# Kernel tuning notes

Measured on AMD Instinct MI355X. Metric: run time of the kernel, lower is better.

The kernel has to match this reference:

```python
import jax, jax.numpy as jnp
from jax import lax

D_MODEL = 1024
BATCH = 4
SEQ = 8192
DEPTH = 2

N_MEM = 256
GRID_W = 64
EPS = 1e-6
Q_BLOCK = 128
NEG_INF = -1e30

D_FF = 2816

MLA_HEADS = 8
MLA_Q_LORA = 256
MLA_KV_LORA = 128
MLA_NOPE = 64
MLA_ROPE = 32
MLA_QK = MLA_NOPE + MLA_ROPE
MLA_V = 64
ROPE_THETA = 10000.0

SWA_HEADS = 4
SWA_KV_HEADS = 2
SWA_GROUP = SWA_HEADS // SWA_KV_HEADS
SWA_DH = 64
SWA_WINDOW = 128

NA_HEADS = 4
NA_DH = 64
NA_KR = 8
NA_KC = 16

MEM_HEADS = 4
MEM_DH = 64

MLA_IN = MLA_Q_LORA + MLA_KV_LORA + MLA_ROPE
SWA_IN = (SWA_HEADS + 2 * SWA_KV_HEADS) * SWA_DH
NA_IN = 3 * NA_HEADS * NA_DH
MIX_IN = MLA_IN + SWA_IN + NA_IN
MLA_OUT = MLA_HEADS * MLA_V
SWA_OUT = SWA_HEADS * SWA_DH
NA_OUT = NA_HEADS * NA_DH
MIX_WIDTH = MLA_OUT + SWA_OUT + NA_OUT


def rms_norm(x, g):
    xf = x.astype(jnp.float32)
    y = xf * lax.rsqrt(jnp.mean(xf * xf, axis=-1, keepdims=True) + EPS)
    return (y * g.astype(jnp.float32)).astype(x.dtype)


def softmax_f32(s, dtype):
    return jax.nn.softmax(s.astype(jnp.float32), axis=-1).astype(dtype)


def swiglu(x, w_in, w_out):
    g, u = jnp.split(x @ w_in, 2, axis=-1)
    return (jax.nn.silu(g) * u) @ w_out


def alibi_slopes(n):
    return 2.0 ** (-8.0 * jnp.arange(1, n + 1, dtype=jnp.float32) / n)


def rope_tables(S):
    inv = 1.0 / (ROPE_THETA ** (jnp.arange(0, MLA_ROPE, 2, dtype=jnp.float32) / MLA_ROPE))
    ang = jnp.arange(S, dtype=jnp.float32)[:, None] * inv[None, :]
    return jnp.cos(ang), jnp.sin(ang)


def apply_rope(x, cos, sin):
    x1, x2 = jnp.split(x, 2, axis=-1)
    c = cos[None, :, None, :].astype(x.dtype)
    s = sin[None, :, None, :].astype(x.dtype)
    return jnp.concatenate([x1 * c - x2 * s, x1 * s + x2 * c], axis=-1)


def mla_mixer(z, q_norm_g, w_uq, kv_norm_g, w_ukv, q_gain, k_gain):
    B, S, _ = z.shape
    cq, ckv, k_rope = jnp.split(z, [MLA_Q_LORA, MLA_Q_LORA + MLA_KV_LORA], axis=-1)
    q = (rms_norm(cq, q_norm_g) @ w_uq).reshape(B, S, MLA_HEADS, MLA_QK)
    kv = (rms_norm(ckv, kv_norm_g) @ w_ukv).reshape(B, S, MLA_HEADS, MLA_NOPE + MLA_V)
    k_nope, v = jnp.split(kv, [MLA_NOPE], axis=-1)
    k_rope = jnp.broadcast_to(k_rope[:, :, None, :], (B, S, MLA_HEADS, MLA_ROPE))
    k = jnp.concatenate([k_nope, k_rope], axis=-1)
    q = rms_norm(q, q_gain)
    k = rms_norm(k, k_gain)
    cos, sin = rope_tables(S)
    q = jnp.concatenate([q[..., :MLA_NOPE], apply_rope(q[..., MLA_NOPE:], cos, sin)], axis=-1)
    k = jnp.concatenate([k[..., :MLA_NOPE], apply_rope(k[..., MLA_NOPE:], cos, sin)], axis=-1)
    scale = MLA_QK ** -0.5
    nb = S // Q_BLOCK
    qb = q.reshape(B, nb, Q_BLOCK, MLA_HEADS, MLA_QK).transpose(1, 0, 2, 3, 4)

    def block(qi):
        s = jnp.einsum('bqhd,bkhd->bhqk', qi, k).astype(jnp.float32) * scale
        p = softmax_f32(s, v.dtype)
        return jnp.einsum('bhqk,bkhv->bqhv', p, v)

    o = lax.map(block, qb)
    return o.transpose(1, 0, 2, 3, 4).reshape(B, S, MLA_OUT)


def swa_mixer(z, q_gain, k_gain, sink):
    B, S, _ = z.shape
    q, k, v = jnp.split(z, [SWA_HEADS * SWA_DH, (SWA_HEADS + SWA_KV_HEADS) * SWA_DH], axis=-1)
    q = rms_norm(q.reshape(B, S, SWA_HEADS, SWA_DH), q_gain)
    k = rms_norm(k.reshape(B, S, SWA_KV_HEADS, SWA_DH), k_gain)
    v = v.reshape(B, S, SWA_KV_HEADS, SWA_DH)
    nb = S // Q_BLOCK
    qb = q.reshape(B, nb, Q_BLOCK, SWA_KV_HEADS, SWA_GROUP, SWA_DH)

    def band(t):
        tp = jnp.pad(t, ((0, 0), (Q_BLOCK, Q_BLOCK), (0, 0), (0, 0)))
        tp = tp.reshape(B, nb + 2, Q_BLOCK, SWA_KV_HEADS, SWA_DH)
        return jnp.concatenate([tp[:, :nb], tp[:, 1:nb + 1], tp[:, 2:]], axis=2)

    kb, vb = band(k), band(v)
    s = jnp.einsum('bnqhgd,bnkhd->bnhgqk', qb, kb).astype(jnp.float32) * (SWA_DH ** -0.5)
    qpos = jnp.arange(S, dtype=jnp.int32).reshape(nb, Q_BLOCK)
    kpos = jnp.arange(nb, dtype=jnp.int32)[:, None] * Q_BLOCK - Q_BLOCK + jnp.arange(3 * Q_BLOCK, dtype=jnp.int32)[None, :]
    dist = jnp.abs(qpos[:, :, None] - kpos[:, None, :])
    valid = (dist <= SWA_WINDOW) & (kpos[:, None, :] >= 0) & (kpos[:, None, :] < S)
    slopes = alibi_slopes(SWA_HEADS).reshape(SWA_KV_HEADS, SWA_GROUP)
    s = s - slopes[None, None, :, :, None, None] * dist.astype(jnp.float32)[None, :, None, None, :, :]
    s = jnp.where(valid[None, :, None, None, :, :], s, NEG_INF)
    sink_col = jnp.broadcast_to(
        sink.astype(jnp.float32).reshape(SWA_KV_HEADS, SWA_GROUP)[None, None, :, :, None, None],
        s.shape[:-1] + (1,))
    p = softmax_f32(jnp.concatenate([s, sink_col], axis=-1), v.dtype)[..., :-1]
    o = jnp.einsum('bnhgqk,bnkhd->bnqhgd', p, vb)
    return o.reshape(B, S, SWA_OUT)


def na_mixer(z, q_gain, k_gain, rel_bias):
    B, S, _ = z.shape
    rows = S // GRID_W
    kr = min(NA_KR, rows)
    q, k, v = jnp.split(z, 3, axis=-1)
    q = rms_norm(q.reshape(B, rows, GRID_W, NA_HEADS, NA_DH), q_gain)
    k = rms_norm(k.reshape(B, rows, GRID_W, NA_HEADS, NA_DH), k_gain)
    v = v.reshape(B, rows, GRID_W, NA_HEADS, NA_DH)
    cols = jnp.arange(GRID_W, dtype=jnp.int32)
    c0 = jnp.clip(cols - NA_KC // 2, 0, GRID_W - NA_KC)
    col_idx = c0[:, None] + jnp.arange(NA_KC, dtype=jnp.int32)[None, :]
    dc_idx = col_idx - cols[:, None] + (NA_KC - 1)
    scale = NA_DH ** -0.5

    def row_block(args):
        r, q_r = args
        r0 = jnp.clip(r - kr // 2, 0, rows - kr)
        k_rows = lax.dynamic_slice_in_dim(k, r0, kr, axis=1)
        v_rows = lax.dynamic_slice_in_dim(v, r0, kr, axis=1)
        k_win = k_rows[:, :, col_idx]
        v_win = v_rows[:, :, col_idx]
        s = jnp.einsum('bqhd,brqkhd->bhqrk', q_r, k_win).astype(jnp.float32) * scale
        dr_idx = r0 + jnp.arange(kr, dtype=jnp.int32) - r + (NA_KR - 1)
        bias = rel_bias[:, dr_idx][:, :, dc_idx]
        s = s + bias.transpose(0, 2, 1, 3).astype(jnp.float32)[None]
        p = softmax_f32(s.reshape(B, NA_HEADS, GRID_W, kr * NA_KC), v.dtype)
        p = p.reshape(B, NA_HEADS, GRID_W, kr, NA_KC)
        return jnp.einsum('bhqrk,brqkhd->bqhd', p, v_win)

    o = lax.map(row_block, (jnp.arange(rows, dtype=jnp.int32), q.transpose(1, 0, 2, 3, 4)))
    return o.transpose(1, 0, 2, 3, 4).reshape(B, S, NA_OUT)


def mem_xattn(h, mem, mem_g, w_q, w_kv, q_gain, k_gain, w_o):
    B, S, _ = h.shape
    M = mem.shape[1]
    m = rms_norm(mem, mem_g)
    q = rms_norm((h @ w_q).reshape(B, S, MEM_HEADS, MEM_DH), q_gain)
    kv = (m @ w_kv).reshape(B, M, 2, MEM_HEADS, MEM_DH)
    k = rms_norm(kv[:, :, 0], k_gain)
    v = kv[:, :, 1]
    s = jnp.einsum('bshd,bmhd->bhsm', q, k).astype(jnp.float32) * (MEM_DH ** -0.5)
    p = softmax_f32(s, v.dtype)
    o = jnp.einsum('bhsm,bmhd->bshd', p, v).reshape(B, S, MEM_HEADS * MEM_DH)
    return o @ w_o


def setup_inputs(seed: int = 0) -> dict:
    key = jax.random.key(seed)
    ks = iter(jax.random.split(key, 40))
    L = DEPTH

    def w(shape, fan_in):
        return jax.random.normal(next(ks), shape, jnp.float32) * (fan_in ** -0.5)

    def gain(shape):
        return 1.0 + 0.02 * jax.random.normal(next(ks), shape, jnp.float32)

    return {
        "x": jax.random.normal(next(ks), (BATCH, SEQ, D_MODEL), jnp.float32),
        "mem": jax.random.normal(next(ks), (BATCH, N_MEM, D_MODEL), jnp.float32),
        "ffn1_norm": gain((L, D_MODEL)),
        "ffn1_w_in": w((L, D_MODEL, 2 * D_FF), D_MODEL),
        "ffn1_w_out": w((L, D_FF, D_MODEL), D_FF),
        "mix_norm": gain((L, D_MODEL)),
        "w_mix_in": w((L, D_MODEL, MIX_IN), D_MODEL),
        "mla_q_norm": gain((L, MLA_Q_LORA)),
        "mla_w_uq": w((L, MLA_Q_LORA, MLA_HEADS * MLA_QK), MLA_Q_LORA),
        "mla_kv_norm": gain((L, MLA_KV_LORA)),
        "mla_w_ukv": w((L, MLA_KV_LORA, MLA_HEADS * (MLA_NOPE + MLA_V)), MLA_KV_LORA),
        "mla_q_gain": gain((L, MLA_QK)),
        "mla_k_gain": gain((L, MLA_QK)),
        "swa_q_gain": gain((L, SWA_DH)),
        "swa_k_gain": gain((L, SWA_DH)),
        "swa_sink": 0.5 * jax.random.normal(next(ks), (L, SWA_HEADS), jnp.float32),
        "na_q_gain": gain((L, NA_DH)),
        "na_k_gain": gain((L, NA_DH)),
        "na_rel_bias": 0.1 * jax.random.normal(next(ks), (L, NA_HEADS, 2 * NA_KR - 1, 2 * NA_KC - 1), jnp.float32),
        "grp_out_gain": gain((L, MIX_WIDTH)),
        "w_mix_out": w((L, MIX_WIDTH, D_MODEL), MIX_WIDTH),
        "mem_norm_x": gain((L, D_MODEL)),
        "mem_norm_m": gain((L, D_MODEL)),
        "mem_w_q": w((L, D_MODEL, MEM_HEADS * MEM_DH), D_MODEL),
        "mem_w_kv": w((L, D_MODEL, 2 * MEM_HEADS * MEM_DH), D_MODEL),
        "mem_q_gain": gain((L, MEM_DH)),
        "mem_k_gain": gain((L, MEM_DH)),
        "mem_w_o": w((L, MEM_HEADS * MEM_DH, D_MODEL), MEM_HEADS * MEM_DH),
        "ffn2_norm": gain((L, D_MODEL)),
        "ffn2_w_in": w((L, D_MODEL, 2 * D_FF), D_MODEL),
        "ffn2_w_out": w((L, D_FF, D_MODEL), D_FF),
        "block_norm": gain((L, D_MODEL)),
    }


# ... rest of the reference not shown
```

## Files before the change

kernel.hip:

```cpp
#include <hip/hip_runtime.h>
#include <hip/hip_cooperative_groups.h>
#include <cstdio>
#include <cstdint>
namespace cg = cooperative_groups;

#ifndef MK_PER_PHASE
#define MK_PER_PHASE 0
#endif

#ifndef PHMASK
#define PHMASK 0xffff
#endif
#define LAS __attribute__((address_space(3)))
#define DI __device__ __forceinline__
typedef unsigned short bf16_t;
typedef short bf16x8 __attribute__((ext_vector_type(8)));
typedef short s16x4 __attribute__((ext_vector_type(4)));
typedef float f32x2 __attribute__((ext_vector_type(2)));
typedef float f32x4 __attribute__((ext_vector_type(4)));
typedef float f32x16 __attribute__((ext_vector_type(16)));
typedef unsigned u32x2 __attribute__((ext_vector_type(2)));
typedef unsigned u32x4 __attribute__((ext_vector_type(4)));
typedef __bf16 bf16x2_t __attribute__((ext_vector_type(2)));

// ... 45 lines not shown
    int nM, nN, nwg, G, c;
    DI void init(int M_, int N_, int G_, int c_) { nM = M_ / BM; nN = N_ / BM; nwg = nM * nN; G = G_; c = c_; }
    DI bool next(int i, Unit& u) const {
        const long L = (long)i * G + c; if (L >= nwg) return false;
        int wgid = (int)L; { const int q = nwg / NXCD, r = nwg % NXCD, xcd = wgid % NXCD, off = wgid / NXCD; wgid = (xcd < r ? xcd * (q + 1) : r * (q + 1) + (xcd - r) * q) + off; }
        const int nig = WGM * nN, gid = wgid / nig, fm = gid * WGM, gsz = (nM - fm) < WGM ? (nM - fm) : WGM;
        u.pm = fm + ((wgid % nig) % gsz); u.pn = (wgid % nig) / gsz; return true;
    }
};

DI float rstd_from16(const float* SS, size_t row, int fq) {
    const f32x4 v = *(const f32x4*)(SS + row * 16 + 4 * fq); float s = (v.x + v.y) + (v.z + v.w);
    s += __shfl_xor(s, 16); s += __shfl_xor(s, 32); return rsqrtf(s * (1.0f / 1024.0f) + EPS);
}
struct EpiSwiGLU {
    static constexpr bool PERM = true;
    bf16_t* H; const float* SS;
    DI void operator()(const f32x4 (&acc)[2][2][4][2], const Unit& u, int wr, int wc, int fr, int fq) const {
        const int col0 = u.pn * 128 + wc * 32 + 8 * fq;
#pragma unroll
        for (int ai = 0; ai < 2; ++ai)
#pragma unroll
            for (int m = 0; m < 4; ++m) {
                const size_t row = (size_t)u.pm * BM + ai * HALF + wr * 64 + m * 16 + fr;
                const float rs = rstd_from16(SS, row, fq);
                float hv[8];
#pragma unroll
                for (int n = 0; n < 2; ++n)
#pragma unroll
                    for (int e = 0; e < 4; ++e) {
                        const float g = acc[ai][0][m][n][e] * rs, uu = acc[ai][1][m][n][e] * rs;
                        const float sg = g * __builtin_amdgcn_rcpf(1.0f + __builtin_amdgcn_exp2f(-g * LOG2E));
                        hv[n * 4 + e] = sg * uu;
                    }
                *(u32x4*)(H + row * DFF + col0) = pack8(hv);
            }
    }
};
struct EpiResid {
    static constexpr bool PERM = true;
    bf16_t* xb; float* SS; float alpha;
    DI void operator()(const f32x4 (&acc)[2][2][4][2], const Unit& u, int wr, int wc, int fr, int fq) const {
        const int col0 = u.pn * BM + wc * 32 + 8 * fq;
#pragma unroll
        for (int ai = 0; ai < 2; ++ai) {
            u32x4 pre[4][2];
#pragma unroll
            for (int m = 0; m < 4; ++m)
#pragma unroll
                for (int bj = 0; bj < 2; ++bj)
                    pre[m][bj] = *(const u32x4*)(xb + ((size_t)u.pm * BM + ai * HALF + wr * 64 + m * 16 + fr) * DM + col0 + bj * HALF);
#pragma unroll
            for (int m = 0; m < 4; ++m) {
                const size_t row = (size_t)u.pm * BM + ai * HALF + wr * 64 + m * 16 + fr;
                float ss = 0.f;
#pragma unroll
                for (int bj = 0; bj < 2; ++bj) {
                    float v[8]; unpack8(pre[m][bj], v);
#pragma unroll
                    for (int n = 0; n < 2; ++n)
#pragma unroll
                        for (int e = 0; e < 4; ++e) { v[n * 4 + e] += acc[ai][bj][m][n][e] * alpha; ss += v[n * 4 + e] * v[n * 4 + e]; }
                    *(u32x4*)(xb + row * DM + col0 + bj * HALF) = pack8(v);
                }
                ss += __shfl_xor(ss, 16); ss += __shfl_xor(ss, 32);
                if (fq == 0) SS[row * 16 + u.pn * 4 + wc] = ss;
            }
        }
    }
};
template <int MODE> struct EpiScale {
    static constexpr bool PERM = true;
    bf16_t* O; int ldc; const float* ssrc; float* part;
    DI void operator()(const f32x4 (&acc)[2][2][4][2], const Unit& u, int wr, int wc, int fr, int fq) const {
        const int col0 = u.pn * BM + wc * 32 + 8 * fq;
#pragma unroll
        for (int ai = 0; ai < 2; ++ai)
#pragma unroll
            for (int m = 0; m < 4; ++m) {
                const size_t row = (size_t)u.pm * BM + ai * HALF + wr * 64 + m * 16 + fr;
                float rs = 1.0f;
                if constexpr (MODE == 1) rs = rstd_from16(ssrc, row, fq);
                if constexpr (MODE == 2) { const f32x2 v = *(const f32x2*)(ssrc + row * 16 + 2 * fq); float s = v.x + v.y; s += __shfl_xor(s, 16); s += __shfl_xor(s, 32); rs = rsqrtf(s * (1.0f / 256.0f) + EPS); }
                if constexpr (MODE == 3) { float s = ssrc[row * 16 + 8 + fq]; s += __shfl_xor(s, 16); s += __shfl_xor(s, 32); rs = rsqrtf(s * (1.0f / 128.0f) + EPS); }
#pragma unroll
                for (int bj = 0; bj < 2; ++bj) {
                    float v[8]; float ss = 0.f;
// ... 43 lines not shown
        for (int b = 0; b < 2; ++b)
#pragma unroll
            for (int m = 0; m < 4; ++m)
#pragma unroll
                for (int n = 0; n < 2; ++n) acc[a][b][m][n] = (f32x4){0.f, 0.f, 0.f, 0.f};
    bf16x8 At[4][2], B0[2][2], B1[2][2];
    const char* cA = (const char*)g.A + (size_t)cur.pm * tstepA; const char* cB = (const char*)g.Bt + (size_t)cur.pn * tstepB;
    PG8_STAGE(PG8_SB(0, 0), cB, voffB); PG8_STAGE(PG8_SB(0, 1), cB + hstepB, voffB); PG8_STAGE(PG8_SA(0, 0), cA, voffA); PG8_STAGE(PG8_SA(0, 1), cA + hstepA, voffA);
    if (wr == 1) PG8_BAR;
    PG8_WAIT_V(2); PG8_BAR;
    PG8_STAGE(PG8_SB(1, 0), cB + kstep, voffB); PG8_STAGE(PG8_SA(1, 0), cA + kstep, voffA); PG8_STAGE(PG8_SB(1, 1), cB + hstepB + kstep, voffB);
    PG8_WAIT_V(6); PG8_BAR;
    for (;;) {
        const bool has_next = S.next(ui + 1, nxt);
        const char* nA = has_next ? (const char*)g.A + (size_t)nxt.pm * tstepA : cA; const char* nB = has_next ? (const char*)g.Bt + (size_t)nxt.pn * tstepB : cB;
        for (int t = 0; t < nt; t += 2) {
            const bool last = (t == nt - 2);
            const char* a1 = cA + (size_t)(t + 1) * kstep;
            const char* a2 = last ? nA : cA + (size_t)(t + 2) * kstep; const char* b2 = last ? nB : cB + (size_t)(t + 2) * kstep;
            const char* a3 = a2 + kstep; const char* b3 = b2 + kstep;
            PG8_LDB(B0, 0, 0); PG8_LDB(B1, 0, 1); PG8_SCHED; PG8_LDA(At, 0, 0); PG8_STAGE(PG8_SA(1, 1), a1 + hstepA, voffA);
            PG8_WAIT_V(8); PG8_WAIT_L(0); PG8_BAR; PG8_MMA(0, 0, At, B0); PG8_MMA(0, 1, At, B1); PG8_BAR; PG8_SCHED;
            PG8_LDA(At, 0, 1); PG8_STAGE(PG8_SB(0, 0), b2, voffB); PG8_STAGE(PG8_SB(0, 1), b2 + hstepB, voffB); PG8_STAGE(PG8_SA(0, 0), a2, voffA);
            PG8_WAIT_V(8); PG8_WAIT_L(0); PG8_BAR; PG8_MMA(1, 0, At, B0); PG8_MMA(1, 1, At, B1); PG8_BAR; PG8_SCHED;
            PG8_LDB(B0, 1, 0); PG8_LDB(B1, 1, 1); PG8_SCHED; PG8_LDA(At, 1, 0); PG8_STAGE(PG8_SA(0, 1), a2 + hstepA, voffA);
            PG8_WAIT_V(8); PG8_WAIT_L(0); PG8_BAR; PG8_MMA(0, 0, At, B0); PG8_MMA(0, 1, At, B1); PG8_BAR; PG8_SCHED;
            PG8_LDA(At, 1, 1); PG8_STAGE(PG8_SB(1, 0), b3, voffB); PG8_STAGE(PG8_SB(1, 1), b3 + hstepB, voffB); PG8_STAGE(PG8_SA(1, 0), a3, voffA);
            PG8_WAIT_V(8); PG8_WAIT_L(0); PG8_BAR; PG8_MMA(1, 0, At, B0); PG8_MMA(1, 1, At, B1); PG8_BAR; PG8_SCHED;
        }
        if (wr == 0) PG8_BAR;
        E(acc, cur, wr, wc, fr, fq);
        if (!has_next) break;
#pragma unroll
        for (int a = 0; a < 2; ++a)
#pragma unroll
            for (int b = 0; b < 2; ++b)
#pragma unroll
                for (int m = 0; m < 4; ++m)
#pragma unroll
                    for (int n = 0; n < 2; ++n) acc[a][b][m][n] = (f32x4){0.f, 0.f, 0.f, 0.f};
        cur = nxt; cA = nA; cB = nB; ++ui;
        if (wr == 1) PG8_BAR;
    }
    PG8_WAIT_V(0);
// ... 7 lines not shown
#undef PG8_WAIT_V
#undef PG8_WAIT_L
#undef PG8_BAR
#undef PG8_SCHED
}
}

#define LDS_BAR() asm volatile("s_waitcnt lgkmcnt(0)\n\ts_barrier" ::: "memory")
enum { AT_MLA = 0, AT_SWA = 1, AT_NA = 2, AT_MEM = 3 };
struct AttnP {
    const bf16_t* Q; int ldq; int qoff;
    const bf16_t* K; const bf16_t* V;
    bf16_t* O; int ldo; int ooff;
    const float* qg; const float* kg;
    const float* sink; const float* relb;
};
DI float max3f(float a, float b, float c) { float r; asm("v_max3_f32 %0, %1, %2, %3" : "=v"(r) : "v"(a), "v"(b), "v"(c)); return r; }
DI int crow(int r, int hi) { return (r & 3) + 8 * (r >> 2) + 4 * hi; }
DI s16x4 vtr(LAS const unsigned char* p) { typedef short v4i16_t __attribute__((ext_vector_type(4))); return __builtin_bit_cast(s16x4, __builtin_amdgcn_ds_read_tr16_b64_v4i16((LAS v4i16_t*)p)); }

template <int T>
DI void attn_unit(const AttnP& P, const int b, const int h, const int qb, LAS unsigned char* lds) {
    constexpr int DQK = (T == AT_MLA) ? 96 : 64, NS = DQK / 16, KS = DQK * 2 + 16, VS = 192, KBUF = 64 * KS, VBUF = 64 * VS, KCH = DQK / 8;
    constexpr int KOFF = 0, VOFF = 2 * 13312, BOFF = VOFF + 2 * VBUF;
    int tid = threadIdx.x; asm volatile("" : "+v"(tid));
    const int lane = tid & 63, wid = __builtin_amdgcn_readfirstlane(tid >> 6), r32 = lane & 31, hi = lane >> 5;
    const int q0 = qb * 256, qpos = q0 + 32 * wid + r32;
    const size_t qrow = (size_t)b * SEQ + qpos;
    int nt, kbase0; int na_r = 0, na_r0w = 0, na_kr0 = 0;
    if constexpr (T == AT_MLA) { nt = SEQ / 64; kbase0 = 0; }
// ... 94 lines not shown
                p0 = __builtin_amdgcn_mfma_f32_32x32x16_bf16(k0, qf[s], p0, 0, 0, 0);
                p1 = __builtin_amdgcn_mfma_f32_32x32x16_bf16(k1, qf[s], p1, 0, 0, 0);
            }
            if constexpr (T == AT_SWA) {
#pragma unroll
                for (int r = 0; r < 16; ++r) {
                    const int kp0 = kb0 + crow(r, hi), kp1 = kp0 + 32;
                    const int d0 = abs(qpos - kp0), d1 = abs(qpos - kp1);
                    p0[r] = (d0 <= 128 && kp0 >= 0 && kp0 < SEQ) ? p0[r] - slope2 * (float)d0 : -1e30f;
                    p1[r] = (d1 <= 128 && kp1 >= 0 && kp1 < SEQ) ? p1[r] - slope2 * (float)d1 : -1e30f;
                }
            }
            if constexpr (T == AT_NA) {
                const int dr = (na_kr0 + t) - na_r + 7;
                const LAS float* bt = (const LAS float*)(lds + BOFF) + dr * 31 + 15 - na_c;
                const LAS unsigned char* vb = lds + VOFF + (t & 1) * VBUF + vfo;
#define NA_EL(PX, r, KO) do { const int kc_ = crow(r, hi) + (KO); const bool ok_ = (unsigned)(kc_ - na_c0) < 16u; const float b_ = bt[ok_ ? kc_ : na_c]; PX[r] = ok_ ? PX[r] + b_ : -1e30f; } while (0)
#define NA_PV(s_, PA) do { const s16x4 a0 = vtr(vb + (16 * (s_)) * VS), a1 = vtr(vb + (16 * (s_) + 8) * VS), c0 = vtr(vb + (16 * (s_)) * VS + 64), c1 = vtr(vb + (16 * (s_) + 8) * VS + 64); \
                    const bf16x8 v0 = __builtin_shufflevector(a0, a1, 0, 1, 2, 3, 4, 5, 6, 7), v1 = __builtin_shufflevector(c0, c1, 0, 1, 2, 3, 4, 5, 6, 7); \
                    o0 = __builtin_amdgcn_mfma_f32_32x32x16_bf16(v0, PA, o0, 0, 0, 0); o1 = __builtin_amdgcn_mfma_f32_32x32x16_bf16(v1, PA, o1, 0, 0, 0); } while (0)
                const bool lo_half = ((wid & 1) == 0);
                float mx = -1e30f;
                if (lo_half) {
#pragma unroll
                    for (int r = 0; r < 16; ++r) { NA_EL(p0, r, 0); mx = fmaxf(mx, p0[r]); }
#pragma unroll
                    for (int r = 0; r < 4; ++r) { NA_EL(p1, r, 32); mx = fmaxf(mx, p1[r]); }
                } else {
#pragma unroll
                    for (int r = 12; r < 16; ++r) { NA_EL(p0, r, 0); mx = fmaxf(mx, p0[r]); }
#pragma unroll
                    for (int r = 0; r < 16; ++r) { NA_EL(p1, r, 32); mx = fmaxf(mx, p1[r]); }
                }
                mx = fmaxf(mx, __shfl_xor(mx, 32));
                const float mn = fmaxf(fmaxf(m_run, mx), -1e20f);
                const float alpha = __builtin_amdgcn_exp2f(m_run - mn);
                m_run = mn; l_run *= alpha;
                if (__any(alpha != 1.0f)) {
#pragma unroll
                    for (int r = 0; r < 16; ++r) { o0[r] *= alpha; o1[r] *= alpha; }
                }
                float ps = 0.f; u32x4 w;
                if (lo_half) {
#pragma unroll
                    for (int r = 0; r < 16; ++r) { p0[r] = __builtin_amdgcn_exp2f(p0[r] - mn); ps += p0[r]; }
#pragma unroll
                    for (int r = 0; r < 4; ++r) { p1[r] = __builtin_amdgcn_exp2f(p1[r] - mn); ps += p1[r]; }
                    w.x = pk2(p0[0], p0[1]); w.y = pk2(p0[2], p0[3]); w.z = pk2(p0[4], p0[5]); w.w = pk2(p0[6], p0[7]); const bf16x8 q0_ = __builtin_bit_cast(bf16x8, w);
                    w.x = pk2(p0[8], p0[9]); w.y = pk2(p0[10], p0[11]); w.z = pk2(p0[12], p0[13]); w.w = pk2(p0[14], p0[15]); const bf16x8 q1_ = __builtin_bit_cast(bf16x8, w);
                    w.x = pk2(p1[0], p1[1]); w.y = pk2(p1[2], p1[3]); w.z = 0u; w.w = 0u; const bf16x8 q2_ = __builtin_bit_cast(bf16x8, w);
                    NA_PV(0, q0_); NA_PV(1, q1_); NA_PV(2, q2_);
                } else {
#pragma unroll
                    for (int r = 12; r < 16; ++r) { p0[r] = __builtin_amdgcn_exp2f(p0[r] - mn); ps += p0[r]; }
#pragma unroll
                    for (int r = 0; r < 16; ++r) { p1[r] = __builtin_amdgcn_exp2f(p1[r] - mn); ps += p1[r]; }
                    w.x = 0u; w.y = 0u; w.z = pk2(p0[12], p0[13]); w.w = pk2(p0[14], p0[15]); const bf16x8 q1_ = __builtin_bit_cast(bf16x8, w);
                    w.x = pk2(p1[0], p1[1]); w.y = pk2(p1[2], p1[3]); w.z = pk2(p1[4], p1[5]); w.w = pk2(p1[6], p1[7]); const bf16x8 q2_ = __builtin_bit_cast(bf16x8, w);
                    w.x = pk2(p1[8], p1[9]); w.y = pk2(p1[10], p1[11]); w.z = pk2(p1[12], p1[13]); w.w = pk2(p1[14], p1[15]); const bf16x8 q3_ = __builtin_bit_cast(bf16x8, w);
                    NA_PV(1, q1_); NA_PV(2, q2_); NA_PV(3, q3_);
                }
                l_run += ps;
#undef NA_EL
#undef NA_PV
            } else {
            float mx = fmaxf(p0[0], p1[0]);
#pragma unroll
            for (int r = 1; r < 16; ++r) mx = fmaxf(mx, fmaxf(p0[r], p1[r]));
            mx = fmaxf(mx, __shfl_xor(mx, 32));
            const float mn = fmaxf(fmaxf(m_run, mx), -1e20f);
            const float alpha = __builtin_amdgcn_exp2f(m_run - mn);
            m_run = mn; l_run *= alpha;
            if (__any(alpha != 1.0f)) {
#pragma unroll
                for (int r = 0; r < 16; ++r) { o0[r] *= alpha; o1[r] *= alpha; }
            }
            float ps = 0.f;
#pragma unroll
            for (int r = 0; r < 16; ++r) { p0[r] = __builtin_amdgcn_exp2f(p0[r] - mn); p1[r] = __builtin_amdgcn_exp2f(p1[r] - mn); ps += p0[r] + p1[r]; }
            l_run += ps;
            bf16x8 pa[4];
            { u32x4 w;
              w.x = pk2(p0[0], p0[1]); w.y = pk2(p0[2], p0[3]); w.z = pk2(p0[4], p0[5]); w.w = pk2(p0[6], p0[7]); pa[0] = __builtin_bit_cast(bf16x8, w);
              w.x = pk2(p0[8], p0[9]); w.y = pk2(p0[10], p0[11]); w.z = pk2(p0[12], p0[13]); w.w = pk2(p0[14], p0[15]); pa[1] = __builtin_bit_cast(bf16x8, w);
              w.x = pk2(p1[0], p1[1]); w.y = pk2(p1[2], p1[3]); w.z = pk2(p1[4], p1[5]); w.w = pk2(p1[6], p1[7]); pa[2] = __builtin_bit_cast(bf16x8, w);
              w.x = pk2(p1[8], p1[9]); w.y = pk2(p1[10], p1[11]); w.z = pk2(p1[12], p1[13]); w.w = pk2(p1[14], p1[15]); pa[3] = __builtin_bit_cast(bf16x8, w); }
            const LAS unsigned char* vb = lds + VOFF + (t & 1) * VBUF + vfo;
#pragma unroll
            for (int s = 0; s < 4; ++s) {
                const s16x4 a0 = vtr(vb + (16 * s) * VS), a1 = vtr(vb + (16 * s + 8) * VS), c0 = vtr(vb + (16 * s) * VS + 64), c1 = vtr(vb + (16 * s + 8) * VS + 64);
                const bf16x8 v0 = __builtin_shufflevector(a0, a1, 0, 1, 2, 3, 4, 5, 6, 7), v1 = __builtin_shufflevector(c0, c1, 0, 1, 2, 3, 4, 5, 6, 7);
                o0 = __builtin_amdgcn_mfma_f32_32x32x16_bf16(v0, pa[s], o0, 0, 0, 0);
                o1 = __builtin_amdgcn_mfma_f32_32x32x16_bf16(v1, pa[s], o1, 0, 0, 0);
            }
            }
        }
        if (more) AT_STORE((t + 1) & 1);
        LDS_BAR();
    }
#undef AT_LOAD
#undef AT_STORE
    float l_tot = l_run + __shfl_xor(l_run, 32);
    if constexpr (T == AT_SWA) l_tot += __builtin_amdgcn_exp2f(P.sink[h] * LOG2E - m_run);
    const float inv = 1.0f / l_tot;
    bf16_t* dst = P.O + qrow * P.ldo + P.ooff + h * 64 + 4 * hi;
#pragma unroll
    for (int g = 0; g < 4; ++g) {
        u32x2 w0, w1;
        w0.x = pk2(o0[4 * g] * inv, o0[4 * g + 1] * inv); w0.y = pk2(o0[4 * g + 2] * inv, o0[4 * g + 3] * inv);
        w1.x = pk2(o1[4 * g] * inv, o1[4 * g + 1] * inv); w1.y = pk2(o1[4 * g + 2] * inv, o1[4 * g + 3] * inv);
        *(u32x2*)(dst + 8 * g) = w0; *(u32x2*)(dst + 32 + 8 * g) = w1;
    }
}


DI void mla_unit(const AttnP& P, const int b, const int h, const int qb, LAS unsigned char* lds) {
    constexpr int DQK = 96, NS = 6, KS = 208, VS = 192, KBUF = 64 * KS, VBUF = 64 * VS, NT = SEQ / 64;
    constexpr int KOFF = 0, VOFF = 3 * KBUF;
    int tid = threadIdx.x; asm volatile("" : "+v"(tid));
// ... 117 lines not shown
#undef ML_PTRS
#undef ML_MFMA_FULL
#undef ML_MFMA_FIRST
#undef ML_MFMA_LAST
#undef ML_LOAD
#undef ML_STORE
#undef ML_SB
#undef ML_NOPS
#undef ML_LSUM
#undef ML_VLD
#undef ML_KLD
#undef ML_PVM
#undef ML_QKM
#undef ML_SOFTMAX
    const float inv = 1.0f / o2[0];
    bf16_t* dst = P.O + qrow * P.ldo + P.ooff + h * 64 + 4 * hi;
#pragma unroll
    for (int g = 0; g < 4; ++g) {
        u32x2 w0, w1;
        w0.x = pk2(o0[4 * g] * inv, o0[4 * g + 1] * inv); w0.y = pk2(o0[4 * g + 2] * inv, o0[4 * g + 3] * inv);
        w1.x = pk2(o1[4 * g] * inv, o1[4 * g + 1] * inv); w1.y = pk2(o1[4 * g + 2] * inv, o1[4 * g + 3] * inv);
        *(u32x2*)(dst + 8 * g) = w0; *(u32x2*)(dst + 32 + 8 * g) = w1;
    }
}


DI void glds16(const void* gsrc, unsigned lds_dst) { unsigned keep;
    asm volatile("s_mov_b32 %0, m0\n\ts_mov_b32 m0, %2\n\ts_nop 0\n\tglobal_load_lds_dwordx4 %1, off\n\ts_mov_b32 m0, %0" : "=&s"(keep) : "v"(gsrc), "s"(lds_dst) : "memory"); }
DI void mla_unit_fast(const AttnP& P, const int b, const int h, const int qb, LAS unsigned char* lds) {
    constexpr int DQK = 96, NS = 6, KS = 208, VS = 192, KBUF = 64 * KS, VBUF = 64 * VS, SLOT = KBUF + VBUF, NT = SEQ / 64;
// ... 89 lines not shown
        MF_VLD(fc_, 0); MF_VLD(fd_, 1); MF_VLD(fa_, 2); MF_VLD(fb_, 3);
        MF_SMX(pB0, 0, pa0); MF_SMX(pB0, 8, pa1); MF_SMX(pB1, 0, pa2); MF_SMX(pB1, 8, pa3);
        MF_PVM(fc_, pa0); MF_PVM(fd_, pa1); MF_PVM(fa_, pa2); MF_PVM(fb_, pa3);
        LDS_BAR();
    }
#undef MF_DMA
#undef MF_SB
#undef MF_VLD
#undef MF_KLD
#undef MF_PVM
#undef MF_QKM
#undef MF_SMX
#undef MF_LAND
#undef MF_ITER
    const float inv = 1.0f / (l_run + __shfl_xor(l_run, 32));
    bf16_t* dst = P.O + qrow * P.ldo + P.ooff + h * 64 + 4 * hi;
#pragma unroll
    for (int g = 0; g < 4; ++g) {
        u32x2 w0, w1;
        w0.x = pk2(o0[4 * g] * inv, o0[4 * g + 1] * inv); w0.y = pk2(o0[4 * g + 2] * inv, o0[4 * g + 3] * inv);
        w1.x = pk2(o1[4 * g] * inv, o1[4 * g + 1] * inv); w1.y = pk2(o1[4 * g + 2] * inv, o1[4 * g + 3] * inv);
        *(u32x2*)(dst + 8 * g) = w0; *(u32x2*)(dst + 32 + 8 * g) = w1;
    }
}

DI void wprep_item(const float* W, int K, int N, const float* gain, bf16_t* WT, int mapmode, LAS float* scr, int item, int lane) {
    const int nblk = N / 32, kb = item / nblk, nb = item % nblk, k0 = 64 * kb, n0 = 32 * nb;
    int row0 = n0;
    if (mapmode == 1) { const int j = (n0 < DFF) ? n0 : n0 - DFF; row0 = 256 * (j / 128) + (j % 128) + ((n0 < DFF) ? 0 : 128); }
    if (mapmode == 2) row0 = (n0 < 416) ? n0 : n0 + 96;
// ... 206 lines not shown
                        float o0[8], o1[8];
#pragma unroll
                        for (int j = 0; j < 8; ++j) { o0[j] = f[j] * rs * kgain[sub * 16 + j]; o1[j] = f[8 + j] * rs * kgain[sub * 16 + 8 + j]; }
                        *(u32x4*)(kdst + sub * 16) = pack8(o0); *(u32x4*)(kdst + sub * 16 + 8) = pack8(o1);
                    } else {
                        const int i0 = 4 * (sub - 4); float y1[4], y2[4];
#pragma unroll
                        for (int j = 0; j < 4; ++j) { float c, sn; rope_cs(s, i0 + j, c, sn);
                            const float aa = x1[j] * rs * kgain[64 + i0 + j], bb2 = x2[j] * rs * kgain[80 + i0 + j];
                            y1[j] = aa * c - bb2 * sn; y2[j] = aa * sn + bb2 * c; }
                        u32x2 w; w.x = pk2(y1[0], y1[1]); w.y = pk2(y1[2], y1[3]); *(u32x2*)(kdst + 64 + i0) = w;
                        w.x = pk2(y2[0], y2[1]); w.y = pk2(y2[2], y2[3]); *(u32x2*)(kdst + 80 + i0) = w;
                    }
                }
            } else if (sp == 5) { if (!(PHMASK & 64)) continue;
                { AttnP P{QR, 768, 0, KF, KVR, OB, 1024, 0, a.in[11] + l * 96, nullptr, nullptr, nullptr};
                  const float* qgp = a.in[11] + l * 96; const float* kgp = a.in[12] + l * 96;
                  float gq = fmaxf(fabsf(qgp[lane]), (lane < 32) ? fabsf(qgp[64 + lane]) : 0.f), gk = fmaxf(fabsf(kgp[lane]), (lane < 32) ? fabsf(kgp[64 + lane]) : 0.f);
#pragma unroll
                  for (int o = 1; o < 64; o <<= 1) { gq = fmaxf(gq, __shfl_xor(gq, o)); gk = fmaxf(gk, __shfl_xor(gk, o)); }
                  const float Bnd = 9.797958971f * LOG2E * 1.02f * gq * gk;
                  if (G == 256 && Bnd <= 20.0f) {
                      for (int i = 0; i < 4; ++i) { const int bh = (vcu >> 5) * 4 + i, qb = vcu & 31; mla_unit_fast(P, bh >> 3, bh & 7, qb, lds); }
                  } else if (G == 256) {
                      for (int i = 0; i < 4; ++i) { const int bh = (vcu >> 5) * 4 + i, qb = vcu & 31; mla_unit(P, bh >> 3, bh & 7, qb, lds); }
                  } else {
                      for (int U = vcu; U < 1024; U += G) { const int bh = (U & 255) >> 3, qb = (U & 7) | ((U >> 8) << 3); mla_unit(P, bh >> 3, bh & 7, qb, lds); }
                  } }
#ifndef ONLY_MLA
                { AttnP P{Z, ZW, 512, Z + 768, Z + 896, OB, 1024, 512, a.in[13] + l * 64, a.in[14] + l * 64, a.in[15] + l * 4, nullptr};
                  for (int U = vcu; U < 512; U += G) attn_unit<AT_SWA>(P, U >> 7, (U >> 5) & 3, U & 31, lds); }
                { AttnP P{Z, ZW, 1024, Z + 1280, Z + 1536, OB, 1024, 768, a.in[16] + l * 64, a.in[17] + l * 64, nullptr, a.in[18] + (size_t)l * 4 * 465};
                  for (int U = vcu; U < 512; U += G) attn_unit<AT_NA>(P, U >> 7, (U >> 5) & 3, U & 31, lds); }
#endif
            } else if (sp == 6) { if (!(PHMASK & 128)) continue;
                for (int m = gw; m < M; m += 4 * NGW) {
                    u32x4 w[4][2];
#pragma unroll
                    for (int r = 0; r < 4; ++r) { const int mr = (m + r * NGW < M) ? m + r * NGW : m; const bf16_t* orow = OB + (size_t)mr * 1024 + lane * 16;
                        w[r][0] = *(const u32x4*)orow; w[r][1] = *(const u32x4*)(orow + 8); }
#pragma unroll
                    for (int r = 0; r < 4; ++r) { if (r > 0 && m + r * NGW >= M) continue; const int mr = m + r * NGW; bf16_t* orow = OB + (size_t)mr * 1024 + lane * 16;
                        float t0[8], t1[8]; unpack8(w[r][0], t0); unpack8(w[r][1], t1); float ss = 0.f;
#pragma unroll
                        for (int j = 0; j < 8; ++j) ss += t0[j] * t0[j] + t1[j] * t1[j];
                        ss += __shfl_xor(ss, 1); ss += __shfl_xor(ss, 2); ss += __shfl_xor(ss, 4); ss += __shfl_xor(ss, 8);
                        const float so = __shfl_xor(ss, 16);
                        if (lane < 32) ss += so;
                        const float rs = rsqrtf(ss * ((lane < 32) ? (1.0f / 512.0f) : (1.0f / 256.0f)) + EPS);
#pragma unroll
                        for (int j = 0; j < 8; ++j) { t0[j] *= rs; t1[j] *= rs; }
                        *(u32x4*)orow = pack8(t0); *(u32x4*)(orow + 8) = pack8(t1); }
                }
            } else if (sp == 7) { if (!(PHMASK & 256)) continue;
                pg8::Gemm g{OB, wl + WO_MO, M, 1024, 1024, 1024, 1024}; SO.init(M, 1024, G, bx);
                pg8::EpiResid E{XB, SS, 1.0f};
                pg8::gemm_phase(lds, g, SO, E);
            } else if (sp == 8) { if (!(PHMASK & 512)) continue;
                pg8::Gemm g{XB, wl + WO_MQ, M, 256, 1024, 1024, 1024}; SO.init(M, 256, G, bx);
                pg8::EpiScale<1> E{QM, 256, SS, nullptr};
                pg8::gemm_phase(lds, g, SO, E);
            } else if (sp == 9) { if (!(PHMASK & 1024)) continue;
                const bf16_t* mkv = MKV + (size_t)l * BATCH * NMEM * 512;
                AttnP P{QM, 256, 0, mkv, mkv, OM, 256, 0, a.in[25] + l * 64, a.in[26] + l * 64, nullptr, nullptr};
                for (int U = vcu; U < 512; U += G) attn_unit<AT_MEM>(P, U >> 7, (U >> 5) & 3, U & 31, lds);
            } else if (sp == 10) { if (!(PHMASK & 2048)) continue;
                pg8::Gemm g{OM, wl + WO_MOUT, M, 1024, 256, 256, 256}; SO.init(M, 1024, G, bx);
                pg8::EpiResid E{XB, SS, 1.0f};
                pg8::gemm_phase(lds, g, SO, E);
            } else if (sp == 13) {
                const float* gn = a.in[31] + l * 1024; const bool lastl = (l == NLAYER - 1);
                const f32x4 g0 = *(const f32x4*)(gn + lane * 16), g1 = *(const f32x4*)(gn + lane * 16 + 4), g2 = *(const f32x4*)(gn + lane * 16 + 8), g3 = *(const f32x4*)(gn + lane * 16 + 12);
                for (int m = gw; m < M; m += 4 * NGW) {
                    u32x4 w[4][2];
#pragma unroll
                    for (int r = 0; r < 4; ++r) { const int mr = (m + r * NGW < M) ? m + r * NGW : m; const bf16_t* xrow = XB + (size_t)mr * DM + lane * 16;
                        w[r][0] = *(const u32x4*)xrow; w[r][1] = *(const u32x4*)(xrow + 8); }
#pragma unroll
                    for (int r = 0; r < 4; ++r) { if (r > 0 && m + r * NGW >= M) continue; const int mr = m + r * NGW; bf16_t* xrow = XB + (size_t)mr * DM + lane * 16;
// ... 6 lines not shown
#pragma unroll
                        for (int j = 0; j < 8; ++j) s2 += t0[j] * t0[j] + t1[j] * t1[j];
                        if (lastl) {
                            float* orow = XR + (size_t)mr * DM + lane * 16;
                            *(f32x4*)orow = (f32x4){t0[0], t0[1], t0[2], t0[3]}; *(f32x4*)(orow + 4) = (f32x4){t0[4], t0[5], t0[6], t0[7]};
                            *(f32x4*)(orow + 8) = (f32x4){t1[0], t1[1], t1[2], t1[3]}; *(f32x4*)(orow + 12) = (f32x4){t1[4], t1[5], t1[6], t1[7]};
                        } else {
                            *(u32x4*)xrow = pack8(t0); *(u32x4*)(xrow + 8) = pack8(t1);
                            s2 = wave_sum(s2);
                            if (lane < 16) SS[(size_t)mr * 16 + lane] = (lane == 0) ? s2 : 0.f;
                        } }
                }
            }
        }
#if !MK_PER_PHASE
        if (ph + 1 < ph_hi) xcd_barrier(gbar);
#endif
    }
}

extern "C" void kernel_launch(void* const* d_in, const int* in_sizes, int n_in, void* d_out, int out_size, void* d_ws, size_t ws_size, hipStream_t stream) {
    static int grid = 0;
    if (grid == 0) {
        if (n_in != 32 || out_size != M * DM || ws_size < WS_END) { fprintf(stderr, "kernel_launch: unexpected shapes (n_in %d, out %d, ws %zu)\n", n_in, out_size, ws_size); grid = -1; return; }
        int dev = 0, cus = 0, per_cu = 0;
        hipGetDevice(&dev);
        hipDeviceGetAttribute(&cus, hipDeviceAttributeMultiprocessorCount, dev);
        hipFuncSetAttribute((const void*)mk_fwd, hipFuncAttributeMaxDynamicSharedMemorySize, LDS_BYTES);
        hipOccupancyMaxActiveBlocksPerMultiprocessor(&per_cu, (const void*)mk_fwd, 512, LDS_BYTES);
        if (per_cu < 1) { fprintf(stderr, "kernel_launch: occupancy query gave %d\n", per_cu); per_cu = 1; }
        (void)hipGetLastError();
// ... 17 lines not shown
```

Before: 4.901 ms.

## Fuse per-group output RMSNorm into attention epilogues and out-projection K-segment scaling

Each attention mixer now writes per-head sums of squares of its normalized output into a side buffer, and the separate per-row group-RMSNorm phase (sp 6) is deleted. The out-projection GEMM splits its K loop into the MLA, SWA and NA column segments and rescales the accumulator between segments using those sums, folding the group norms into the residual epilogue. The grid barrier after the now-empty phase is dropped. The neighbourhood-attention path is also simplified to the generic masked softmax path, which removes the half-wave specialised code and may do extra MFMA work.

```diff
diff --git a/kernel.hip b/kernel.hip
--- a/kernel.hip
+++ b/kernel.hip
@@ -83,7 +83,7 @@
     s += __shfl_xor(s, 16); s += __shfl_xor(s, 32); return rsqrtf(s * (1.0f / 1024.0f) + EPS);
 }
 struct EpiSwiGLU {
-    static constexpr bool PERM = true;
+    static constexpr bool PERM = true, KSCALE = false;
     bf16_t* H; const float* SS;
     DI void operator()(const f32x4 (&acc)[2][2][4][2], const Unit& u, int wr, int wc, int fr, int fq) const {
         const int col0 = u.pn * 128 + wc * 32 + 8 * fq;
@@ -107,7 +107,7 @@
     }
 };
 struct EpiResid {
-    static constexpr bool PERM = true;
+    static constexpr bool PERM = true, KSCALE = false;
     bf16_t* xb; float* SS; float alpha;
     DI void operator()(const f32x4 (&acc)[2][2][4][2], const Unit& u, int wr, int wc, int fr, int fq) const {
         const int col0 = u.pn * BM + wc * 32 + 8 * fq;
@@ -138,8 +138,60 @@
         }
     }
 };
+struct EpiResidKS {
+    static constexpr bool PERM = true, KSCALE = true;
+    bf16_t* xb; float* SS; float alpha; const float* sso;
+    DI void kscale(f32x4 (&acc)[2][2][4][2], const Unit& u, int wr, int fr, int fq, int seg) const {
+        const float* sp = sso + ((size_t)u.pm * BM + wr * 64 + fr) * 16 + 4 * fq;
+#pragma unroll
+        for (int ai = 0; ai < 2; ++ai)
+#pragma unroll
+            for (int m = 0; m < 4; ++m) {
+                const f32x4 v = *(const f32x4*)(sp + (ai * HALF + m * 16) * 16); const float s = (v.x + v.y) + (v.z + v.w);
+                float num, den;
+                if (seg == 0) { num = (__shfl(s, fr) + __shfl(s, fr + 16)) * (1.0f / 512.0f); den = __shfl(s, fr + 32) * (1.0f / 256.0f); }
+                else          { num = __shfl(s, fr + 32) * (1.0f / 256.0f); den = __shfl(s, fr + 48) * (1.0f / 256.0f); }
+                const float f = rsqrtf(num + EPS) * __builtin_amdgcn_sqrtf(den + EPS);
+#pragma unroll
+                for (int bj = 0; bj < 2; ++bj)
+#pragma unroll
+                    for (int n = 0; n < 2; ++n) acc[ai][bj][m][n] = acc[ai][bj][m][n] * f;
+                asm volatile("" ::: "memory");
+            }
+    }
+    DI void operator()(const f32x4 (&acc)[2][2][4][2], const Unit& u, int wr, int wc, int fr, int fq) const {
+        const float* sp = sso + ((size_t)u.pm * BM + wr * 64 + fr) * 16 + 4 * fq;
+        bf16_t* xp = xb + ((size_t)u.pm * BM + wr * 64 + fr) * DM + u.pn * BM + wc * 32 + 8 * fq;
+        float* ssp = SS + ((size_t)u.pm * BM + wr * 64 + fr) * 16 + u.pn * 4 + wc;
+#pragma unroll
+        for (int ai = 0; ai < 2; ++ai) {
+            u32x4 pre[4][2]; float sg[4];
+#pragma unroll
+            for (int m = 0; m < 4; ++m) {
+#pragma unroll
+                for (int bj = 0; bj < 2; ++bj) pre[m][bj] = *(const u32x4*)(xp + (ai * HALF + m * 16) * DM + bj * HALF);
+                const f32x4 v = *(const f32x4*)(sp + (ai * HALF + m * 16) * 16); sg[m] = (v.x + v.y) + (v.z + v.w);
+            }
+#pragma unroll
+            for (int m = 0; m < 4; ++m) {
+                const float sc = alpha * rsqrtf(__shfl(sg[m], fr + 48) * (1.0f / 256.0f) + EPS); float ss = 0.f;
+#pragma unroll
+                for (int bj = 0; bj < 2; ++bj) {
+                    float v[8]; unpack8(pre[m][bj], v);
+#pragma unroll
+                    for (int n = 0; n < 2; ++n)
+#pragma unroll
+                        for (int e = 0; e < 4; ++e) { v[n * 4 + e] += acc[ai][bj][m][n][e] * sc; ss += v[n * 4 + e] * v[n * 4 + e]; }
+                    *(u32x4*)(xp + (ai * HALF + m * 16) * DM + bj * HALF) = pack8(v);
+                }
+                ss += __shfl_xor(ss, 16); ss += __shfl_xor(ss, 32);
+                if (fq == 0) ssp[(ai * HALF + m * 16) * 16] = ss;
+            }
+        }
+    }
+};
 template <int MODE> struct EpiScale {
-    static constexpr bool PERM = true;
+    static constexpr bool PERM = true, KSCALE = false;
     bf16_t* O; int ldc; const float* ssrc; float* part;
     DI void operator()(const f32x4 (&acc)[2][2][4][2], const Unit& u, int wr, int wc, int fr, int fq) const {
         const int col0 = u.pn * BM + wc * 32 + 8 * fq;
@@ -213,7 +265,10 @@
     for (;;) {
         const bool has_next = S.next(ui + 1, nxt);
         const char* nA = has_next ? (const char*)g.A + (size_t)nxt.pm * tstepA : cA; const char* nB = has_next ? (const char*)g.Bt + (size_t)nxt.pn * tstepB : cB;
-        for (int t = 0; t < nt; t += 2) {
+        int tb_ = 0;
+        for (int seg_ = 0; ; ++seg_) {
+        int te_ = nt; if constexpr (Epi::KSCALE) { asm volatile("" : "+s"(seg_)); te_ = (seg_ == 0) ? 8 : (seg_ == 1) ? 12 : nt; }
+        for (int t = tb_; t < te_; t += 2) {
             const bool last = (t == nt - 2);
             const char* a1 = cA + (size_t)(t + 1) * kstep;
             const char* a2 = last ? nA : cA + (size_t)(t + 2) * kstep; const char* b2 = last ? nB : cB + (size_t)(t + 2) * kstep;
@@ -227,6 +282,9 @@
             PG8_LDA(At, 1, 1); PG8_STAGE(PG8_SB(1, 0), b3, voffB); PG8_STAGE(PG8_SB(1, 1), b3 + hstepB, voffB); PG8_STAGE(PG8_SA(1, 0), a3, voffA);
             PG8_WAIT_V(8); PG8_WAIT_L(0); PG8_BAR; PG8_MMA(1, 0, At, B0); PG8_MMA(1, 1, At, B1); PG8_BAR; PG8_SCHED;
         }
+        if constexpr (Epi::KSCALE) { if (seg_ < 2) { E.kscale(acc, cur, wr, fr, fq, seg_); tb_ = te_; continue; } }
+        break;
+        }
         if (wr == 0) PG8_BAR;
         E(acc, cur, wr, wc, fr, fq);
         if (!has_next) break;
@@ -264,6 +322,7 @@
     bf16_t* O; int ldo; int ooff;
     const float* qg; const float* kg;
     const float* sink; const float* relb;
+    float* sso; int ssocol;
 };
 DI float max3f(float a, float b, float c) { float r; asm("v_max3_f32 %0, %1, %2, %3" : "=v"(r) : "v"(a), "v"(b), "v"(c)); return r; }
 DI int crow(int r, int hi) { return (r & 3) + 8 * (r >> 2) + 4 * hi; }
@@ -388,56 +447,15 @@
             if constexpr (T == AT_NA) {
                 const int dr = (na_kr0 + t) - na_r + 7;
                 const LAS float* bt = (const LAS float*)(lds + BOFF) + dr * 31 + 15 - na_c;
-                const LAS unsigned char* vb = lds + VOFF + (t & 1) * VBUF + vfo;
-#define NA_EL(PX, r, KO) do { const int kc_ = crow(r, hi) + (KO); const bool ok_ = (unsigned)(kc_ - na_c0) < 16u; const float b_ = bt[ok_ ? kc_ : na_c]; PX[r] = ok_ ? PX[r] + b_ : -1e30f; } while (0)
-#define NA_PV(s_, PA) do { const s16x4 a0 = vtr(vb + (16 * (s_)) * VS), a1 = vtr(vb + (16 * (s_) + 8) * VS), c0 = vtr(vb + (16 * (s_)) * VS + 64), c1 = vtr(vb + (16 * (s_) + 8) * VS + 64); \
-                    const bf16x8 v0 = __builtin_shufflevector(a0, a1, 0, 1, 2, 3, 4, 5, 6, 7), v1 = __builtin_shufflevector(c0, c1, 0, 1, 2, 3, 4, 5, 6, 7); \
-                    o0 = __builtin_amdgcn_mfma_f32_32x32x16_bf16(v0, PA, o0, 0, 0, 0); o1 = __builtin_amdgcn_mfma_f32_32x32x16_bf16(v1, PA, o1, 0, 0, 0); } while (0)
-                const bool lo_half = ((wid & 1) == 0);
-                float mx = -1e30f;
-                if (lo_half) {
-#pragma unroll
-                    for (int r = 0; r < 16; ++r) { NA_EL(p0, r, 0); mx = fmaxf(mx, p0[r]); }
-#pragma unroll
-                    for (int r = 0; r < 4; ++r) { NA_EL(p1, r, 32); mx = fmaxf(mx, p1[r]); }
-                } else {
-#pragma unroll
-                    for (int r = 12; r < 16; ++r) { NA_EL(p0, r, 0); mx = fmaxf(mx, p0[r]); }
-#pragma unroll
-                    for (int r = 0; r < 16; ++r) { NA_EL(p1, r, 32); mx = fmaxf(mx, p1[r]); }
+#pragma unroll
+                for (int r = 0; r < 16; ++r) {
+                    const int kc0 = crow(r, hi), kc1 = kc0 + 32;
+                    const bool ok0 = (kc0 >= na_c0) && (kc0 < na_c0 + 16), ok1 = (kc1 >= na_c0) && (kc1 < na_c0 + 16);
+                    const float b0 = bt[ok0 ? kc0 : na_c], b1 = bt[ok1 ? kc1 : na_c];
+                    p0[r] = ok0 ? p0[r] + b0 : -1e30f;
+                    p1[r] = ok1 ? p1[r] + b1 : -1e30f;
                 }
-                mx = fmaxf(mx, __shfl_xor(mx, 32));
-                const float mn = fmaxf(fmaxf(m_run, mx), -1e20f);
-                const float alpha = __builtin_amdgcn_exp2f(m_run - mn);
-                m_run = mn; l_run *= alpha;
-                if (__any(alpha != 1.0f)) {
-#pragma unroll
-                    for (int r = 0; r < 16; ++r) { o0[r] *= alpha; o1[r] *= alpha; }
-                }
-                float ps = 0.f; u32x4 w;
-                if (lo_half) {
-#pragma unroll
-                    for (int r = 0; r < 16; ++r) { p0[r] = __builtin_amdgcn_exp2f(p0[r] - mn); ps += p0[r]; }
-#pragma unroll
-                    for (int r = 0; r < 4; ++r) { p1[r] = __builtin_amdgcn_exp2f(p1[r] - mn); ps += p1[r]; }
-                    w.x = pk2(p0[0], p0[1]); w.y = pk2(p0[2], p0[3]); w.z = pk2(p0[4], p0[5]); w.w = pk2(p0[6], p0[7]); const bf16x8 q0_ = __builtin_bit_cast(bf16x8, w);
-                    w.x = pk2(p0[8], p0[9]); w.y = pk2(p0[10], p0[11]); w.z = pk2(p0[12], p0[13]); w.w = pk2(p0[14], p0[15]); const bf16x8 q1_ = __builtin_bit_cast(bf16x8, w);
-                    w.x = pk2(p1[0], p1[1]); w.y = pk2(p1[2], p1[3]); w.z = 0u; w.w = 0u; const bf16x8 q2_ = __builtin_bit_cast(bf16x8, w);
-                    NA_PV(0, q0_); NA_PV(1, q1_); NA_PV(2, q2_);
-                } else {
-#pragma unroll
-                    for (int r = 12; r < 16; ++r) { p0[r] = __builtin_amdgcn_exp2f(p0[r] - mn); ps += p0[r]; }
-#pragma unroll
-                    for (int r = 0; r < 16; ++r) { p1[r] = __builtin_amdgcn_exp2f(p1[r] - mn); ps += p1[r]; }
-                    w.x = 0u; w.y = 0u; w.z = pk2(p0[12], p0[13]); w.w = pk2(p0[14], p0[15]); const bf16x8 q1_ = __builtin_bit_cast(bf16x8, w);
-                    w.x = pk2(p1[0], p1[1]); w.y = pk2(p1[2], p1[3]); w.z = pk2(p1[4], p1[5]); w.w = pk2(p1[6], p1[7]); const bf16x8 q2_ = __builtin_bit_cast(bf16x8, w);
-                    w.x = pk2(p1[8], p1[9]); w.y = pk2(p1[10], p1[11]); w.z = pk2(p1[12], p1[13]); w.w = pk2(p1[14], p1[15]); const bf16x8 q3_ = __builtin_bit_cast(bf16x8, w);
-                    NA_PV(1, q1_); NA_PV(2, q2_); NA_PV(3, q3_);
-                }
-                l_run += ps;
-#undef NA_EL
-#undef NA_PV
-            } else {
+            }
             float mx = fmaxf(p0[0], p1[0]);
 #pragma unroll
             for (int r = 1; r < 16; ++r) mx = fmaxf(mx, fmaxf(p0[r], p1[r]));
@@ -467,7 +485,6 @@
                 o0 = __builtin_amdgcn_mfma_f32_32x32x16_bf16(v0, pa[s], o0, 0, 0, 0);
                 o1 = __builtin_amdgcn_mfma_f32_32x32x16_bf16(v1, pa[s], o1, 0, 0, 0);
             }
-            }
         }
         if (more) AT_STORE((t + 1) & 1);
         LDS_BAR();
@@ -477,6 +494,11 @@
     float l_tot = l_run + __shfl_xor(l_run, 32);
     if constexpr (T == AT_SWA) l_tot += __builtin_amdgcn_exp2f(P.sink[h] * LOG2E - m_run);
     const float inv = 1.0f / l_tot;
+    if (P.sso) { float ss_ = 0.f;
+#pragma unroll
+        for (int r = 0; r < 16; ++r) { const float a_ = o0[r] * inv, b_ = o1[r] * inv; ss_ += a_ * a_ + b_ * b_; }
+        ss_ += __shfl_xor(ss_, 32);
+        if (hi == 0) P.sso[qrow * 16 + P.ssocol + h] = ss_; }
     bf16_t* dst = P.O + qrow * P.ldo + P.ooff + h * 64 + 4 * hi;
 #pragma unroll
     for (int g = 0; g < 4; ++g) {
@@ -624,6 +646,11 @@
 #undef ML_QKM
 #undef ML_SOFTMAX
     const float inv = 1.0f / o2[0];
+    if (P.sso) { float ss_ = 0.f;
+#pragma unroll
+        for (int r = 0; r < 16; ++r) { const float a_ = o0[r] * inv, b_ = o1[r] * inv; ss_ += a_ * a_ + b_ * b_; }
+        ss_ += __shfl_xor(ss_, 32);
+        if (hi == 0) P.sso[qrow * 16 + P.ssocol + h] = ss_; }
     bf16_t* dst = P.O + qrow * P.ldo + P.ooff + h * 64 + 4 * hi;
 #pragma unroll
     for (int g = 0; g < 4; ++g) {
@@ -743,6 +770,11 @@
 #undef MF_LAND
 #undef MF_ITER
     const float inv = 1.0f / (l_run + __shfl_xor(l_run, 32));
+    if (P.sso) { float ss_ = 0.f;
+#pragma unroll
+        for (int r = 0; r < 16; ++r) { const float a_ = o0[r] * inv, b_ = o1[r] * inv; ss_ += a_ * a_ + b_ * b_; }
+        ss_ += __shfl_xor(ss_, 32);
+        if (hi == 0) P.sso[qrow * 16 + P.ssocol + h] = ss_; }
     bf16_t* dst = P.O + qrow * P.ldo + P.ooff + h * 64 + 4 * hi;
 #pragma unroll
     for (int g = 0; g < 4; ++g) {
@@ -979,7 +1011,7 @@
                     }
                 }
             } else if (sp == 5) { if (!(PHMASK & 64)) continue;
-                { AttnP P{QR, 768, 0, KF, KVR, OB, 1024, 0, a.in[11] + l * 96, nullptr, nullptr, nullptr};
+                { AttnP P{QR, 768, 0, KF, KVR, OB, 1024, 0, a.in[11] + l * 96, nullptr, nullptr, nullptr, SSZ, 0};
                   const float* qgp = a.in[11] + l * 96; const float* kgp = a.in[12] + l * 96;
                   float gq = fmaxf(fabsf(qgp[lane]), (lane < 32) ? fabsf(qgp[64 + lane]) : 0.f), gk = fmaxf(fabsf(kgp[lane]), (lane < 32) ? fabsf(kgp[64 + lane]) : 0.f);
 #pragma unroll
@@ -993,33 +1025,15 @@
                       for (int U = vcu; U < 1024; U += G) { const int bh = (U & 255) >> 3, qb = (U & 7) | ((U >> 8) << 3); mla_unit(P, bh >> 3, bh & 7, qb, lds); }
                   } }
 #ifndef ONLY_MLA
-                { AttnP P{Z, ZW, 512, Z + 768, Z + 896, OB, 1024, 512, a.in[13] + l * 64, a.in[14] + l * 64, a.in[15] + l * 4, nullptr};
+                { AttnP P{Z, ZW, 512, Z + 768, Z + 896, OB, 1024, 512, a.in[13] + l * 64, a.in[14] + l * 64, a.in[15] + l * 4, nullptr, SSZ, 8};
                   for (int U = vcu; U < 512; U += G) attn_unit<AT_SWA>(P, U >> 7, (U >> 5) & 3, U & 31, lds); }
-                { AttnP P{Z, ZW, 1024, Z + 1280, Z + 1536, OB, 1024, 768, a.in[16] + l * 64, a.in[17] + l * 64, nullptr, a.in[18] + (size_t)l * 4 * 465};
+                { AttnP P{Z, ZW, 1024, Z + 1280, Z + 1536, OB, 1024, 768, a.in[16] + l * 64, a.in[17] + l * 64, nullptr, a.in[18] + (size_t)l * 4 * 465, SSZ, 12};
                   for (int U = vcu; U < 512; U += G) attn_unit<AT_NA>(P, U >> 7, (U >> 5) & 3, U & 31, lds); }
 #endif
-            } else if (sp == 6) { if (!(PHMASK & 128)) continue;
-                for (int m = gw; m < M; m += 4 * NGW) {
-                    u32x4 w[4][2];
-#pragma unroll
-                    for (int r = 0; r < 4; ++r) { const int mr = (m + r * NGW < M) ? m + r * NGW : m; const bf16_t* orow = OB + (size_t)mr * 1024 + lane * 16;
-                        w[r][0] = *(const u32x4*)orow; w[r][1] = *(const u32x4*)(orow + 8); }
-#pragma unroll
-                    for (int r = 0; r < 4; ++r) { if (r > 0 && m + r * NGW >= M) continue; const int mr = m + r * NGW; bf16_t* orow = OB + (size_t)mr * 1024 + lane * 16;
-                        float t0[8], t1[8]; unpack8(w[r][0], t0); unpack8(w[r][1], t1); float ss = 0.f;
-#pragma unroll
-                        for (int j = 0; j < 8; ++j) ss += t0[j] * t0[j] + t1[j] * t1[j];
-                        ss += __shfl_xor(ss, 1); ss += __shfl_xor(ss, 2); ss += __shfl_xor(ss, 4); ss += __shfl_xor(ss, 8);
-                        const float so = __shfl_xor(ss, 16);
-                        if (lane < 32) ss += so;
-                        const float rs = rsqrtf(ss * ((lane < 32) ? (1.0f / 512.0f) : (1.0f / 256.0f)) + EPS);
-#pragma unroll
-                        for (int j = 0; j < 8; ++j) { t0[j] *= rs; t1[j] *= rs; }
-                        *(u32x4*)orow = pack8(t0); *(u32x4*)(orow + 8) = pack8(t1); }
-                }
+            } else if (sp == 6) {
             } else if (sp == 7) { if (!(PHMASK & 256)) continue;
                 pg8::Gemm g{OB, wl + WO_MO, M, 1024, 1024, 1024, 1024}; SO.init(M, 1024, G, bx);
-                pg8::EpiResid E{XB, SS, 1.0f};
+                pg8::EpiResidKS E{XB, SS, 1.0f, SSZ};
                 pg8::gemm_phase(lds, g, SO, E);
             } else if (sp == 8) { if (!(PHMASK & 512)) continue;
                 pg8::Gemm g{XB, wl + WO_MQ, M, 256, 1024, 1024, 1024}; SO.init(M, 256, G, bx);
@@ -1027,7 +1041,7 @@
                 pg8::gemm_phase(lds, g, SO, E);
             } else if (sp == 9) { if (!(PHMASK & 1024)) continue;
                 const bf16_t* mkv = MKV + (size_t)l * BATCH * NMEM * 512;
-                AttnP P{QM, 256, 0, mkv, mkv, OM, 256, 0, a.in[25] + l * 64, a.in[26] + l * 64, nullptr, nullptr};
+                AttnP P{QM, 256, 0, mkv, mkv, OM, 256, 0, a.in[25] + l * 64, a.in[26] + l * 64, nullptr, nullptr, nullptr, 0};
                 for (int U = vcu; U < 512; U += G) attn_unit<AT_MEM>(P, U >> 7, (U >> 5) & 3, U & 31, lds);
             } else if (sp == 10) { if (!(PHMASK & 2048)) continue;
                 pg8::Gemm g{OM, wl + WO_MOUT, M, 1024, 256, 256, 256}; SO.init(M, 1024, G, bx);
@@ -1064,7 +1078,7 @@
             }
         }
 #if !MK_PER_PHASE
-        if (ph + 1 < ph_hi) xcd_barrier(gbar);
+        if (ph + 1 < ph_hi && !(ph > 0 && (ph - 1) % PH_PER_LAYER == 6)) xcd_barrier(gbar);
 #endif
     }
 }
```

Result: no change. 4.849 ms (-1.1%).
